# Kernel optimization log

Measured on AMD Instinct MI355X. Metric: run time of the kernel, lower is better.

Reference implementation:

```python
import jax
import jax.numpy as jnp
from jax import lax

D_MODEL = 1024
BATCH = 8
SEQ = 2048
DEPTH = 1
DEC_BATCH = 32
DEC_SEQ = 1
PAST_LEN = 16384
PAGE_SIZE = 128

EPS = 1e-6
GDN_HEADS = 8
GDN_DK = 128
GDN_DV = 128
CONV_W = 4
GDN_CHUNK = 64
MLA_HEADS = 8
Q_LORA = 512
KV_LORA = 512
NOPE_DIM = 128
ROPE_DIM = 64
V_DIM = 128
ROPE_THETA = 10000.0
Q_BLOCK = 128
MLA_SCALE = (NOPE_DIM + ROPE_DIM) ** -0.5
D_FF = 4 * D_MODEL
QKV_WIDTH = GDN_HEADS * (2 * GDN_DK + GDN_DV)
Z_WIDTH = GDN_HEADS * GDN_DV
LATENT_WIDTH = KV_LORA + ROPE_DIM
GATE_WIDTH = 2 * D_MODEL
OFF_Z = QKV_WIDTH
OFF_BETA = OFF_Z + Z_WIDTH
OFF_DECAY = OFF_BETA + GDN_HEADS
OFF_QDOWN = OFF_DECAY + GDN_HEADS
OFF_KVDOWN = OFF_QDOWN + Q_LORA
OFF_GATES = OFF_KVDOWN + LATENT_WIDTH
IN_WIDTH = OFF_GATES + GATE_WIDTH
IN_SPLITS = (OFF_Z, OFF_BETA, OFF_DECAY, OFF_QDOWN, OFF_KVDOWN, OFF_GATES)


def rms_norm(x, g):
    xf = x.astype(jnp.float32)
    y = xf * lax.rsqrt(jnp.mean(jnp.square(xf), axis=-1, keepdims=True) + EPS)
    return (y * g.astype(jnp.float32)).astype(x.dtype)


def l2_normalize(x):
    xf = x.astype(jnp.float32)
    return xf * lax.rsqrt(jnp.sum(jnp.square(xf), axis=-1, keepdims=True) + EPS)


def apply_rope(x, pos):
    inv = jnp.power(ROPE_THETA, -jnp.arange(0, ROPE_DIM, 2, dtype=jnp.float32) / ROPE_DIM)
    ang = pos.astype(jnp.float32)[:, None] * inv[None, :]
    cos, sin = jnp.cos(ang), jnp.sin(ang)
    if x.ndim == 4:
        cos, sin = cos[:, None, :], sin[:, None, :]
    xf = x.astype(jnp.float32)
    x1, x2 = xf[..., :ROPE_DIM // 2], xf[..., ROPE_DIM // 2:]
    return jnp.concatenate([x1 * cos - x2 * sin, x1 * sin + x2 * cos], axis=-1).astype(x.dtype)


def causal_conv(buf, x, w):
    xpad = jnp.concatenate([buf.astype(x.dtype), x], axis=1)
    t = x.shape[1]
    y = xpad[:, 0:t] * w[0]
    for i in range(1, CONV_W):
        y = y + xpad[:, i:i + t] * w[i]
    return jax.nn.silu(y), xpad[:, -(CONV_W - 1):]


def gdn_inputs(qkv_raw, b, a, conv_buf, conv_w, a_log, dt_bias):
    bsz, t = qkv_raw.shape[:2]
    qkv, new_buf = causal_conv(conv_buf, qkv_raw, conv_w)
    q, k, v = jnp.split(qkv, [GDN_HEADS * GDN_DK, 2 * GDN_HEADS * GDN_DK], axis=-1)
    q = l2_normalize(q.reshape(bsz, t, GDN_HEADS, GDN_DK)) * (GDN_DK ** -0.5)
    k = l2_normalize(k.reshape(bsz, t, GDN_HEADS, GDN_DK))
    v = v.reshape(bsz, t, GDN_HEADS, GDN_DV).astype(jnp.float32)
    beta = jax.nn.sigmoid(b.astype(jnp.float32))
    g = -jnp.exp(a_log.astype(jnp.float32)) * jax.nn.softplus(
        a.astype(jnp.float32) + dt_bias.astype(jnp.float32))
    return q, k, v, g, beta, new_buf


def gdn_chunked(q, k, v, g, beta, s0):
    bsz, t, h, dk = q.shape
    dv = v.shape[-1]
    n = t // GDN_CHUNK

    def to_chunks(arr):
        return jnp.moveaxis(arr, 1, 2).reshape(bsz, h, n, GDN_CHUNK, *arr.shape[3:])

    q, k, v, g, beta = (to_chunks(arr) for arr in (q, k, v, g, beta))
    G = jnp.cumsum(g, axis=-1)
    idx = jnp.arange(GDN_CHUNK)
    incl = idx[:, None] >= idx[None, :]
    strict = idx[:, None] > idx[None, :]
    diff = G[..., :, None] - G[..., None, :]
    decay = jnp.where(incl, jnp.exp(jnp.where(incl, diff, 0.0)), 0.0)
    kb = k * beta[..., None]
    vb = v * beta[..., None]
    L = jnp.where(strict, jnp.einsum('bhnid,bhnjd->bhnij', kb, k) * decay, 0.0)
    rhs = jnp.concatenate([vb, kb * jnp.exp(G)[..., None]], axis=-1)
    sol = lax.linalg.triangular_solve(L, rhs, left_side=True, lower=True, unit_diagonal=True)
    u0, w = sol[..., :dv], sol[..., dv:]
    aqk = jnp.einsum('bhnid,bhnjd->bhnij', q, k) * decay
    qg = q * jnp.exp(G)[..., None]
    kd = k * jnp.exp(G[..., -1:] - G)[..., None]
    g_end = jnp.exp(G[..., -1])
    xs = tuple(jnp.moveaxis(arr, 2, 0) for arr in (u0, w, qg, aqk, kd, g_end))

    def step(s, inp):
        u0_n, w_n, qg_n, aqk_n, kd_n, g_end_n = inp
        u = u0_n - jnp.einsum('bhik,bhkv->bhiv', w_n, s)
        o = jnp.einsum('bhik,bhkv->bhiv', qg_n, s) + jnp.einsum('bhij,bhjv->bhiv', aqk_n, u)
        s = g_end_n[..., None, None] * s + jnp.einsum('bhik,bhiv->bhkv', kd_n, u)
        return s, o

    s, o = lax.scan(step, s0.astype(jnp.float32), xs)
    o = jnp.moveaxis(o, 0, 2).reshape(bsz, h, t, dv)
    return jnp.moveaxis(o, 1, 2), s


def gdn_recurrent(q, k, v, g, beta, s0):
    xs = tuple(jnp.moveaxis(arr, 1, 0) for arr in (q, k, v, g, beta))

    def step(s, inp):
        q_t, k_t, v_t, g_t, b_t = inp
        s = jnp.exp(g_t)[..., None, None] * s
        u = b_t[..., None] * (v_t - jnp.einsum('bhk,bhkv->bhv', k_t, s))
        s = s + jnp.einsum('bhk,bhv->bhkv', k_t, u)
        return s, jnp.einsum('bhk,bhkv->bhv', q_t, s)

    s, o = lax.scan(step, s0.astype(jnp.float32), xs)
    return jnp.moveaxis(o, 0, 1), s


def gdn_output(o, z, gdn_norm):
    bsz, t = o.shape[:2]
    zf = z.reshape(bsz, t, GDN_HEADS, GDN_DV).astype(jnp.float32)
    y = rms_norm(o, gdn_norm) * jax.nn.silu(zf)
    return y.reshape(bsz, t, Z_WIDTH).astype(z.dtype)


def mla_queries_and_latent(q_down, kv_down, pos, q_a_norm, w_uq, kv_a_norm,
                           q_norm_nope, q_norm_rope, k_norm_rope):
    bsz, t = q_down.shape[:2]
    q = (rms_norm(q_down, q_a_norm) @ w_uq).reshape(bsz, t, MLA_HEADS, NOPE_DIM + ROPE_DIM)
    qn = rms_norm(q[..., :NOPE_DIM], q_norm_nope)
    qr = apply_rope(rms_norm(q[..., NOPE_DIM:], q_norm_rope), pos)
    c = rms_norm(kv_down[..., :KV_LORA], kv_a_norm)
    kr = apply_rope(rms_norm(kv_down[..., KV_LORA:], k_norm_rope), pos)
    return qn, qr, jnp.concatenate([c, kr], axis=-1)


def mla_keys(latent, w_uk, w_uv, k_norm_nope):
    bsz, s = latent.shape[:2]
    c = latent[..., :KV_LORA].astype(w_uk.dtype)
    kr = latent[..., KV_LORA:].astype(w_uk.dtype)
    kn = rms_norm((c @ w_uk).reshape(bsz, s, MLA_HEADS, NOPE_DIM), k_norm_nope)
    v = (c @ w_uv).reshape(bsz, s, MLA_HEADS, V_DIM)
    return kn, kr, v


def mla_scores(qn, qr, kn, kr):
    s = jnp.einsum('bqhd,bkhd->bhqk', qn, kn) + jnp.einsum('bqhr,bkr->bhqk', qr, kr)
    return s.astype(jnp.float32) * MLA_SCALE


def mla_prompt_attention(qn, qr, kn, kr, v):
    bsz, t = qn.shape[:2]
    nb = t // Q_BLOCK
    kpos = jnp.arange(t)

    def blocks(arr):
        return jnp.moveaxis(arr.reshape(bsz, nb, Q_BLOCK, *arr.shape[2:]), 1, 0)

    def attend(inp):
        qn_b, qr_b, i = inp
        s = mla_scores(qn_b, qr_b, kn, kr)
        qpos = i * Q_BLOCK + jnp.arange(Q_BLOCK)
        s = jnp.where(kpos[None, :] <= qpos[:, None], s, -jnp.inf)
        p = jax.nn.softmax(s, axis=-1).astype(v.dtype)
        return jnp.einsum('bhqk,bkhd->bqhd', p, v)

    o = lax.map(attend, (blocks(qn), blocks(qr), jnp.arange(nb)))
    return jnp.moveaxis(o, 0, 1).reshape(bsz, t, MLA_HEADS * V_DIM)


def partial_softmax(s, v):
    m = jnp.max(s, axis=-1)
    p = jnp.exp(s - m[..., None])
    acc = jnp.einsum('bhqk,bkhd->bhqd', p.astype(v.dtype), v).astype(jnp.float32)
    return m, jnp.sum(p, axis=-1), acc


def mla_sample_attention(qn, qr, new_latent, cache_l, page_table, w_uk, w_uv, k_norm_nope):
    bsz, t = qn.shape[:2]

    def page_block(phys):
        kn, kr, v = mla_keys(cache_l[phys], w_uk, w_uv, k_norm_nope)
        return partial_softmax(mla_scores(qn, qr, kn, kr), v)

    m_p, l_p, a_p = lax.map(page_block, page_table.T)
    kn, kr, v = mla_keys(new_latent, w_uk, w_uv, k_norm_nope)
    causal = jnp.tril(jnp.ones((t, t), dtype=bool))
    s = jnp.where(causal, mla_scores(qn, qr, kn, kr), -jnp.inf)
    m_s, l_s, a_s = partial_softmax(s, v)
    m = jnp.concatenate([m_p, m_s[None]], axis=0)
    l = jnp.concatenate([l_p, l_s[None]], axis=0)
    a = jnp.concatenate([a_p, a_s[None]], axis=0)
    wgt = jnp.exp(m - jnp.max(m, axis=0))
    o = jnp.sum(wgt[..., None] * a, axis=0) / jnp.sum(wgt * l, axis=0)[..., None]
    return jnp.moveaxis(o, 1, 2).reshape(bsz, t, MLA_HEADS * V_DIM).astype(qn.dtype)


def merge_and_mlp(x, y_a, y_b, gates, w_ya, w_yb, w_o, norm_mlp, w_up, w_down):
    g_a, g_b = jnp.split(jax.nn.sigmoid(gates), 2, axis=-1)
    x = x + (g_a * (y_a @ w_ya) + g_b * (y_b @ w_yb)) @ w_o
    h = jnp.square(jax.nn.relu(rms_norm(x, norm_mlp) @ w_up))
    return x + h @ w_down


def decoder_layer(x_p, x_s, cache_l, gdn_state_l, conv_state_l, page_table,
                  norm_mix, w_in, conv_w, a_log, dt_bias, gdn_norm,
                  q_a_norm, w_uq, kv_a_norm, w_uk, w_uv,
                  q_norm_nope, q_norm_rope, k_norm_nope, k_norm_rope,
                  w_ya, w_yb, w_o, norm_mlp, w_up, w_down):
    def run_group(x, pos, conv_buf, s0, gdn_core, mla_attend):
        qkv_raw, z, b, a, q_down, kv_down, gates = jnp.split(
            rms_norm(x, norm_mix) @ w_in, IN_SPLITS, axis=-1)
        q, k, v, g, beta, new_buf = gdn_inputs(qkv_raw, b, a, conv_buf, conv_w, a_log, dt_bias)
        o_a, s_new = gdn_core(q, k, v, g, beta, s0)
        y_a = gdn_output(o_a, z, gdn_norm)
        qn, qr, latent = mla_queries_and_latent(q_down, kv_down, pos, q_a_norm, w_uq, kv_a_norm,
                                                q_norm_nope, q_norm_rope, k_norm_rope)
        y_b = mla_attend(qn, qr, latent)
        y = merge_and_mlp(x, y_a, y_b, gates, w_ya, w_yb, w_o, norm_mlp, w_up, w_down)
        return y, latent, s_new, new_buf

    bp, tp = x_p.shape[:2]
    y_p, rows_p, s_p, buf_p = run_group(
        x_p, jnp.arange(tp),
        jnp.zeros((bp, CONV_W - 1, QKV_WIDTH), x_p.dtype),
        jnp.zeros((bp, GDN_HEADS, GDN_DK, GDN_DV), jnp.float32),
        gdn_chunked,
        lambda qn, qr, lat: mla_prompt_attention(qn, qr, *mla_keys(lat, w_uk, w_uv, k_norm_nope)))
    past_len = page_table.shape[1] * PAGE_SIZE
    y_s, rows_s, s_s, buf_s = run_group(
        x_s, past_len + jnp.arange(x_s.shape[1]),
        conv_state_l, gdn_state_l,
        gdn_recurrent,
        lambda qn, qr, lat: mla_sample_attention(qn, qr, lat, cache_l, page_table, w_uk, w_uv, k_norm_nope))
    return y_p, y_s, rows_p, s_p, buf_p, rows_s, s_s, buf_s


def setup_inputs(seed: int = 0) -> dict:
    key = jax.random.key(seed)
    k = jax.random.split(key, 32)
    f32 = jnp.float32
    n_pages = PAST_LEN // PAGE_SIZE
# ... rest of the reference not shown
```

## Files before the change

kernel.hip:

```cpp
#include <hip/hip_runtime.h>
#include <cstdio>
#include <cstdint>
namespace pg8 {
#define PG8_LAS __attribute__((address_space(3)))
typedef unsigned short bf16_t;
typedef short bf16x8 __attribute__((ext_vector_type(8)));
typedef float f32x4 __attribute__((ext_vector_type(4)));
typedef unsigned u32x4 __attribute__((ext_vector_type(4)));
constexpr int BM = 256, BK = 64, HALF = 128, HTB = HALF * BK * 2  , STAGE_BYTES = 8 * HTB, NXCD = 8, WGM = 8;

__host__ __device__ __forceinline__ int lds_byte(int r, int c) { const int st = (r >> 4) * 2 + (c >> 5), rr = r & 15, cc = c & 31, ob = rr * 64 + cc * 2; return st * 1024 + (ob ^ (((ob >> 9) & 1) << 5)); }
__host__ __device__ __forceinline__ void stage_rc(int b, int& R, int& C) { const int st = b / 1024, sb = b % 1024, swz = sb ^ (((sb >> 9) & 1) << 5); R = (st >> 1) * 16 + swz / 64; C = (st & 1) * 32 + (swz % 64) / 2; }
__host__ __device__ __forceinline__ int perm32(int rho) { const int n = rho >> 4, i = rho & 15; return 8 * (i >> 2) + 4 * n + (i & 3); }

struct Unit { int pm, pn; };
struct Gemm { const bf16_t* A; const bf16_t* Bt; int M, N, K; };

struct StaticOrder {
    int nM, nN, nwg, G, c;
    __host__ __device__ void init(int M, int N, int G_, int c_) { nM = M / BM; nN = N / BM; nwg = nM * nN; G = G_; c = c_; }
    __host__ __device__ bool next(int i, Unit& u) const {
        const long L = (long)i * G + c; if (L >= nwg) return false;
        int wgid = (int)L; { const int q = nwg / NXCD, r = nwg % NXCD, xcd = wgid % NXCD, off = wgid / NXCD; wgid = (xcd < r ? xcd * (q + 1) : r * (q + 1) + (xcd - r) * q) + off; }
        const int nig = WGM * nN, gid = wgid / nig, fm = gid * WGM, gsz = (nM - fm) < WGM ? (nM - fm) : WGM;
// ... 750 lines not shown
    __syncthreads();
}

__device__ __forceinline__ void p4_rows(const Args& A, int gw, int NGW, int lane) {
    unsigned char* ws = A.ws;
    const bf16* QP = (const bf16*)(ws + WS_QP); bf16* QP2 = (bf16*)(ws + WS_QP2); bf16* KN = (bf16*)(ws + WS_KN);
    const int hh = lane >> 3, l7 = lane & 7;
    for (int m = gw; m < MR; m += NGW) {
        const int pos = m < MP ? (m & (SEQ - 1)) : PAST;
#pragma unroll
        for (int which = 0; which < 2; ++which) {
            const bf16* src = which == 0 ? QP + (size_t)m * 1536 + 16 * lane : KN + (size_t)m * 1024 + 16 * lane;
            const float* gain = (which == 0 ? A.in[I_QNN] : A.in[I_KNN]) + 16 * l7;
            const v4u w0 = *(const v4u*)src, w1 = *(const v4u*)(src + 8);
            float v[16] = {lo16(w0.x), hi16(w0.x), lo16(w0.y), hi16(w0.y), lo16(w0.z), hi16(w0.z), lo16(w0.w), hi16(w0.w),
                           lo16(w1.x), hi16(w1.x), lo16(w1.y), hi16(w1.y), lo16(w1.z), hi16(w1.z), lo16(w1.w), hi16(w1.w)};
            float ss = 0.f;
#pragma unroll
            for (int e = 0; e < 16; ++e) ss += v[e] * v[e];
            ss += __shfl_xor(ss, 1); ss += __shfl_xor(ss, 2); ss += __shfl_xor(ss, 4);
            const float r = 1.f / sqrtf(ss * (1.f / 128.f) + EPS);
#pragma unroll
            for (int e = 0; e < 16; ++e) v[e] = v[e] * r * gain[e];
            v4u o0, o1; o0.x = pk2(v[0], v[1]); o0.y = pk2(v[2], v[3]); o0.z = pk2(v[4], v[5]); o0.w = pk2(v[6], v[7]);
            o1.x = pk2(v[8], v[9]); o1.y = pk2(v[10], v[11]); o1.z = pk2(v[12], v[13]); o1.w = pk2(v[14], v[15]);
            bf16* dst = which == 0 ? QP2 + (size_t)m * 1536 + hh * 192 + 16 * l7 : KN + (size_t)m * 1024 + 16 * lane;
            *(v4u*)dst = o0; *(v4u*)(dst + 8) = o1;
        }
        {
            const v4u w = *(const v4u*)(QP + (size_t)m * 1536 + 1024 + 8 * lane);
            float v[8] = {lo16(w.x), hi16(w.x), lo16(w.y), hi16(w.y), lo16(w.z), hi16(w.z), lo16(w.w), hi16(w.w)};
            float ss = 0.f;
#pragma unroll
            for (int e = 0; e < 8; ++e) ss += v[e] * v[e];
            ss += __shfl_xor(ss, 1); ss += __shfl_xor(ss, 2); ss += __shfl_xor(ss, 4);
            const float r = 1.f / sqrtf(ss * (1.f / 64.f) + EPS);
            float o[8];
#pragma unroll
            for (int e = 0; e < 8; ++e) { const float xn = v[e] * r * A.in[I_QNR][8 * l7 + e]; const float other = __shfl_xor(xn, 4);
                const float ang = (float)pos * ROPE_INV[8 * (l7 & 3) + e]; const float cs = cosf(ang), sn = sinf(ang);
                o[e] = (l7 < 4) ? xn * cs - other * sn : other * sn + xn * cs; }
            v4u ow; ow.x = pk2(o[0], o[1]); ow.y = pk2(o[2], o[3]); ow.z = pk2(o[4], o[5]); ow.w = pk2(o[6], o[7]);
            *(v4u*)(QP2 + (size_t)m * 1536 + hh * 192 + 128 + 8 * l7) = ow;
        }
    }
}
namespace att {
using s16x4 = __attribute__((ext_vector_type(4))) short;
using u32x4 = __attribute__((ext_vector_type(4))) unsigned;
constexpr int SHM_V = 16384, SHM_K = 16384, SHM_KR = 8192;
constexpr int OFF_V = 0, OFF_K = 2 * SHM_V, OFF_KR = OFF_K + 2 * SHM_K, OFF_WS = OFF_KR + 2 * SHM_KR, OFF_QR = OFF_WS + 2048;
constexpr float THR = 8.f;
#define KSWZ(row, colB) ((row) * 256 + ((colB) ^ (((row) & 7) << 4)))
#define KRSWZ(row, colB) ((row) * 128 + ((colB) ^ (((row) & 7) << 4)))
#define SBAR() __builtin_amdgcn_sched_barrier(0)
__device__ __forceinline__ unsigned cvtpk(float lo, float hi) { unsigned r; asm volatile("v_cvt_pk_bf16_f32 %0, %1, %2" : "=v"(r) : "v"(lo), "v"(hi)); return r; }
__device__ __forceinline__ void partialSM(f32x16& p0, f32x16& p1, float& m_reg, float& mn, float& alpha) {
    constexpr float C = MLA_SCALE * 1.4426950408889634f;
    float pmax = p0[0];
#pragma unroll
    for (int r = 1; r < 16; ++r) pmax = fmaxf(pmax, p0[r]);
#pragma unroll
    for (int r = 0; r < 16; ++r) pmax = fmaxf(pmax, p1[r]);
    { auto rr = __builtin_amdgcn_permlane32_swap(__float_as_uint(pmax), __float_as_uint(pmax), false, false);
      pmax = fmaxf(__uint_as_float(rr[0]), __uint_as_float(rr[1])); }
    if (__builtin_expect(__all(pmax - m_reg <= THR / MLA_SCALE), 1)) { mn = m_reg; alpha = 1.f; }
    else { mn = fmaxf(m_reg, pmax); alpha = __builtin_amdgcn_exp2f((m_reg - mn) * C); m_reg = mn; }
    const float mnC = -mn * C;
#pragma unroll
    for (int r = 0; r < 16; ++r) p0[r] = fmaf(p0[r], C, mnC);
#pragma unroll
    for (int r = 0; r < 16; ++r) p1[r] = fmaf(p1[r], C, mnC);
#pragma unroll
    for (int r = 0; r < 16; ++r) p0[r] = __builtin_amdgcn_exp2f(p0[r]);
}
__device__ __forceinline__ void finishSM(f32x16& p0, f32x16& p1, float alpha, float& l_reg, bf16x8& pa0, bf16x8& pa1, bf16x8& pa2, bf16x8& pa3) {
#pragma unroll
    for (int r = 0; r < 16; ++r) p1[r] = __builtin_amdgcn_exp2f(p1[r]);
    float ps = 0;
#pragma unroll
    for (int r = 0; r < 16; ++r) ps += p0[r];
#pragma unroll
    for (int r = 0; r < 16; ++r) ps += p1[r];
    { auto rr = __builtin_amdgcn_permlane32_swap(__float_as_uint(ps), __float_as_uint(ps), false, false);
      ps = __uint_as_float(rr[0]) + __uint_as_float(rr[1]); }
    l_reg = l_reg * alpha + ps;
#define PK4(P, BASE, OUT) do { unsigned a0 = cvtpk(P[BASE + 0], P[BASE + 1]), a1 = cvtpk(P[BASE + 2], P[BASE + 3]);   \
    unsigned b0 = cvtpk(P[BASE + 4], P[BASE + 5]), b1 = cvtpk(P[BASE + 6], P[BASE + 7]);                              \
    auto r0 = __builtin_amdgcn_permlane32_swap(a0, b0, false, false); auto r1 = __builtin_amdgcn_permlane32_swap(a1, b1, false, false); \
    u32x4 w = {r0[0], r1[0], r0[1], r1[1]}; OUT = *reinterpret_cast<bf16x8*>(&w); } while (0)
    PK4(p0, 0, pa0); PK4(p0, 8, pa1); PK4(p1, 0, pa2); PK4(p1, 8, pa3);
#undef PK4
}
__device__ __forceinline__ void qkt(f32x16& p0, f32x16& p1, LAS const unsigned char* Ks, LAS const unsigned char* KRs, const bf16x8* qr, LAS const unsigned char* qrl, int r32, int hi) {
    p0 = f32x16{}; p1 = f32x16{};
#pragma unroll
    for (int d0 = 0; d0 < 8; ++d0) { const int cb = (d0 * 16 + hi * 8) * 2;
        const bf16x8 b0 = *(LAS const bf16x8*)(Ks + KSWZ(r32, cb)), b1 = *(LAS const bf16x8*)(Ks + KSWZ(32 + r32, cb));
        p0 = MFMA32(b0, qr[d0], p0); p1 = MFMA32(b1, qr[d0], p1); if (d0 == 3 || d0 == 7) SBAR(); }
#pragma unroll
    for (int d0 = 0; d0 < 4; ++d0) { const int cb = (d0 * 16 + hi * 8) * 2;
        const bf16x8 b0 = *(LAS const bf16x8*)(KRs + KRSWZ(r32, cb)), b1 = *(LAS const bf16x8*)(KRs + KRSWZ(32 + r32, cb));
        const bf16x8 qq = *(LAS const bf16x8*)(qrl + d0 * 1024);
        p0 = MFMA32(b0, qq, p0); p1 = MFMA32(b1, qq, p1); }
}
__device__ __forceinline__ void cmask(f32x16& p0, f32x16& p1, int key0, int qpos, int hi) {
#pragma unroll
    for (int r = 0; r < 16; ++r) { const int k = key0 + crow(r, hi); if (k > qpos) p0[r] = -1e30f; if (k + 32 > qpos) p1[r] = -1e30f; }
}
__device__ __forceinline__ int v_st(int k, int c) { const int kk = (k & ~0xC) | ((k & 4) << 1) | ((k & 8) >> 1); return ((kk >> 3) * 4 + (c >> 5)) * 512 + ((kk & 7) * 32 + (c & 31)) * 2; }
__device__ __forceinline__ int v_rd_base(int lane) { return ((lane & 3) << 3) | (((lane >> 2) & 3) << 6) | (((lane >> 4) & 1) << 5) | (((lane >> 5) & 1) << 8); }
constexpr int v_rd_off(int d0, int ks, int half) { return d0 * 512 + ks * 4096 + half * 2048; }
template <int OFF> __device__ __forceinline__ s16x4 tr_read(int vb) {
    s16x4 r; asm volatile("ds_read_b64_tr_b16 %0, %1 offset:%2" : "=&v"(r) : "v"(vb), "i"(OFF) : "memory"); return r;
}
template <int D0> __device__ __forceinline__ void pv_one(f32x16& od, int vb, bf16x8 pa0, bf16x8 pa1, bf16x8 pa2, bf16x8 pa3) {
    const s16x4 l0 = tr_read<v_rd_off(D0, 0, 0)>(vb), h0 = tr_read<v_rd_off(D0, 0, 1)>(vb), l1 = tr_read<v_rd_off(D0, 1, 0)>(vb), h1 = tr_read<v_rd_off(D0, 1, 1)>(vb);
    const s16x4 l2 = tr_read<v_rd_off(D0, 2, 0)>(vb), h2 = tr_read<v_rd_off(D0, 2, 1)>(vb), l3 = tr_read<v_rd_off(D0, 3, 0)>(vb), h3 = tr_read<v_rd_off(D0, 3, 1)>(vb);
    asm volatile("s_waitcnt lgkmcnt(0)" ::: "memory"); SBAR();
#define PKV(L, H) (bf16x8){L[0], L[1], L[2], L[3], H[0], H[1], H[2], H[3]}
    od = MFMA32(pa0, PKV(l0, h0), od); od = MFMA32(pa1, PKV(l1, h1), od); od = MFMA32(pa2, PKV(l2, h2), od); od = MFMA32(pa3, PKV(l3, h3), od);
#undef PKV
}
__device__ __forceinline__ void pv_d0(f32x16* o, int vb, bf16x8 pa0, bf16x8 pa1, bf16x8 pa2, bf16x8 pa3) {
    pv_one<0>(o[0], vb, pa0, pa1, pa2, pa3); pv_one<1>(o[1], vb, pa0, pa1, pa2, pa3); pv_one<2>(o[2], vb, pa0, pa1, pa2, pa3); pv_one<3>(o[3], vb, pa0, pa1, pa2, pa3);
}
__device__ __forceinline__ void attn_block(const bf16* __restrict__ Qb, const bf16* __restrict__ Kh, const bf16* __restrict__ KRb, const bf16* __restrict__ Vh,
                                           bf16* __restrict__ Ob, int q0, LAS unsigned char* lds) {
    const int tid = threadIdx.x, wid = __builtin_amdgcn_readfirstlane(tid >> 6), lane = tid & 63, r32 = lane & 31, hi = lane >> 5;
    LAS unsigned char* V_lds = lds + OFF_V; LAS unsigned char* K_lds = lds + OFF_K; LAS unsigned char* KR_lds = lds + OFF_KR;
    LAS float* wsf = (LAS float*)(lds + OFF_WS) + wid * 64; LAS float* li_l = wsf; LAS float* al_l = wsf + 32;
    float m_reg = -1e30f, l_reg = 0; f32x16 o[4] = {}; bf16x8 qr[8];
    LAS unsigned char* qrl = lds + OFF_QR + wid * 4096 + lane * 16;
    { const char* Qw = (const char*)Qb + (size_t)wid * (32 * 1536 * 2); const unsigned qoff = (unsigned)(r32 * 1536 + hi * 8) * 2u;
#pragma unroll
      for (int d0 = 0; d0 < 8; ++d0) qr[d0] = *(const bf16x8*)(Qw + qoff + d0 * 32);
#pragma unroll
      for (int d0 = 0; d0 < 4; ++d0) *(LAS bf16x8*)(qrl + d0 * 1024) = *(const bf16x8*)(Qw + qoff + (8 + d0) * 32); }
    const int qpos = q0 + wid * 32 + r32;
    const int sr = tid >> 4, sc = (tid & 15) * 8, vst0 = v_st(sr, sc), vst1 = v_st(32 + sr, sc);
    const int krr = tid >> 3, krc = (tid & 7) * 8;
    const unsigned voff = (unsigned)(sr * 1024 + sc) * 2u, voffr = (unsigned)(krr * 64 + krc) * 2u;
    const int vb0 = (int)(uintptr_t)V_lds + v_rd_base(lane);
    bf16x8 vs0, vs1, ks0, ks1, krs;
#define SLOAD(k0) do { const char* kb_ = (const char*)Kh + (size_t)(k0) * 2048; const char* vb_ = (const char*)Vh + (size_t)(k0) * 2048; const char* rb_ = (const char*)KRb + (size_t)(k0) * 128; \
    vs0 = *(const bf16x8*)(vb_ + voff); vs1 = *(const bf16x8*)(vb_ + 65536 + voff); ks0 = *(const bf16x8*)(kb_ + voff); ks1 = *(const bf16x8*)(kb_ + 65536 + voff); \
    krs = *(const bf16x8*)(rb_ + voffr); } while (0)
#define SWRITE(b) do { *(LAS bf16x8*)(V_lds + (b) * SHM_V + vst0) = vs0; *(LAS bf16x8*)(V_lds + (b) * SHM_V + vst1) = vs1; const int kc = sc * 2; \
    *(LAS bf16x8*)(K_lds + (b) * SHM_K + KSWZ(sr, kc)) = ks0; *(LAS bf16x8*)(K_lds + (b) * SHM_K + KSWZ(32 + sr, kc)) = ks1; \
    *(LAS bf16x8*)(KR_lds + (b) * SHM_KR + KRSWZ(krr, krc * 2)) = krs; } while (0)
#define SWAIT() asm volatile("s_waitcnt vmcnt(0)" ::: "memory")
#define RESC(a) do { if (__any((a) < 1.f)) { if (hi == 0) al_l[r32] = (a); asm volatile("s_waitcnt lgkmcnt(0)" ::: "memory"); \
    _Pragma("unroll") for (int d = 0; d < 4; ++d) _Pragma("unroll") for (int r = 0; r < 16; ++r) o[d][r] *= al_l[crow(r, hi)]; } } while (0)
    f32x16 p0, p1; float mn, al; bf16x8 pa0, pa1, pa2, pa3;
    const int NT = (q0 + 256) / 64, NM = q0 / 64;
    SLOAD(0); SWAIT(); SWRITE(0); SLOAD(64); __syncthreads();
#pragma unroll 1
    for (int j = 0; j < NT; ++j) {
        const int bf = j & 1;
        SBAR(); qkt(p0, p1, K_lds + bf * SHM_K, KR_lds + bf * SHM_KR, qr, qrl, r32, hi); if (j >= NM) cmask(p0, p1, 64 * j, qpos, hi);
        partialSM(p0, p1, m_reg, mn, al); RESC(al);
        finishSM(p0, p1, al, l_reg, pa0, pa1, pa2, pa3); SBAR();
        if (j + 1 < NT) { SWAIT(); SWRITE(bf ^ 1); }
        if (j + 2 < NT) SLOAD((j + 2) * 64);
        SBAR();
        pv_d0(o, vb0 + bf * SHM_V, pa0, pa1, pa2, pa3);
        __syncthreads();
    }
    if (hi == 0) li_l[r32] = l_reg; asm volatile("s_waitcnt lgkmcnt(0)" ::: "memory");
    char* Ow = (char*)Ob + (size_t)wid * (32 * 1024 * 2);
    unsigned lofs = (unsigned)(4 * hi * 1024 + r32) * 2u; asm volatile("" : "+v"(lofs));
#pragma unroll
    for (int r = 0; r < 16; ++r) { const float rl = __builtin_amdgcn_rcpf(li_l[crow(r, hi)]);
#pragma unroll
        for (int d0 = 0; d0 < 4; ++d0) *(bf16*)(Ow + lofs + (unsigned)(((r & 3) + 8 * (r >> 2)) * 1024 + d0 * 32) * 2u) = (bf16)f2bf(o[d0][r] * rl); }
    __syncthreads();
#undef SLOAD
#undef SWRITE
#undef SWAIT
#undef RESC
}
}

constexpr int DP_CT = 0, DP_KR = 133120, DP_PT = 151552, DP_QK = 153728, DP_QR = 157824;
__device__ __forceinline__ void dec_tables(const Args& A, LAS unsigned char* lds, int j, int tid) {
    const bf16* Qrow = (const bf16*)(A.ws + WS_QP2) + (size_t)(MP + j) * 1536;
#pragma unroll
    for (int q = 0; q < 2; ++q) { const int idx = tid + 512 * q, h = idx >> 7, d = idx & 127; ((LAS float*)(lds + DP_QK))[idx] = bf2f(Qrow[h * 192 + d]) * A.in[I_KNN][d]; }
    { const int h = tid >> 6, e = tid & 63; ((LAS float*)(lds + DP_QR))[tid] = bf2f(Qrow[h * 192 + 128 + e]); }
}
__device__ __forceinline__ void dec_page(const Args& A, LAS unsigned char* lds, int unit, int tid, int lane, int wave) {
    unsigned char* ws = A.ws;
    const int phys = ((const int*)A.in[I_PT])[unit];
    const float* src = A.in[I_CACHE] + (size_t)phys * PAGE * LATW;
#pragma unroll 1
    for (int q0 = 0; q0 < 18; q0 += 6) {
        f32x4 va[6], vb[6];
#pragma unroll
        for (int q = 0; q < 6; ++q) { const int id = (q0 + q) * 512 + tid, row = id / 72, g = id % 72; const float* p = src + (size_t)row * LATW + 8 * g; va[q] = *(const f32x4*)p; vb[q] = *(const f32x4*)(p + 4); }
#pragma unroll
        for (int q = 0; q < 6; ++q) { const int id = (q0 + q) * 512 + tid, row = id / 72, g = id % 72;
            v4u o; o.x = pk2(va[q].x, va[q].y); o.y = pk2(va[q].z, va[q].w); o.z = pk2(vb[q].x, vb[q].y); o.w = pk2(vb[q].z, vb[q].w);
            if (g < 64) *(LAS v4u*)(lds + DP_CT + row * 1040 + g * 16) = o; else *(LAS v4u*)(lds + DP_KR + row * 144 + (g - 64) * 16) = o; }
    }
    __syncthreads();
    const int l31 = lane & 31, hi = lane >> 5, h = wave;
    float ssq[4] = {0.f, 0.f, 0.f, 0.f}, dot[4] = {0.f, 0.f, 0.f, 0.f};
    const bf16* WK = (const bf16*)(ws + WS_WKV);
    LAS const float* QK = (LAS const float*)(lds + DP_QK) + h * 128;
#pragma unroll 1
    for (int e = 0; e < 2; ++e) {
        f32x16 acc[2][4];
#pragma unroll
        for (int mt = 0; mt < 2; ++mt)
#pragma unroll
            for (int nt = 0; nt < 4; ++nt) acc[mt][nt] = f32x16{};
        const bf16* Ab = WK + (size_t)(h * 128 + 64 * e + l31) * 512 + 8 * hi;
        LAS const unsigned char* Bb = lds + DP_CT + l31 * 1040 + hi * 16;
#pragma unroll 2
        for (int ks = 0; ks < 32; ++ks) {
            const bf16x8 a0 = gl_ld8(Ab + 16 * ks), a1 = gl_ld8(Ab + 32 * 512 + 16 * ks);
            bf16x8 bq[4];
#pragma unroll
            for (int nt = 0; nt < 4; ++nt) bq[nt] = lds_ld8(Bb + nt * 32 * 1040 + ks * 32);
#pragma unroll
            for (int nt = 0; nt < 4; ++nt) { acc[0][nt] = MFMA32(a0, bq[nt], acc[0][nt]); acc[1][nt] = MFMA32(a1, bq[nt], acc[1][nt]); }
        }
#pragma unroll
        for (int mt = 0; mt < 2; ++mt)
#pragma unroll
            for (int g = 0; g < 4; ++g) { const f32x4 qv = *(LAS const f32x4*)(QK + 64 * e + 32 * mt + 8 * g + 4 * hi);
#pragma unroll
                for (int nt = 0; nt < 4; ++nt) {
                    const float x0 = acc[mt][nt][4 * g], x1 = acc[mt][nt][4 * g + 1], x2 = acc[mt][nt][4 * g + 2], x3 = acc[mt][nt][4 * g + 3];
                    ssq[nt] += x0 * x0 + x1 * x1 + x2 * x2 + x3 * x3; dot[nt] += x0 * qv.x + x1 * qv.y + x2 * qv.z + x3 * qv.w; } }
    }
#pragma unroll
    for (int nt = 0; nt < 4; ++nt) { ssq[nt] += __shfl_xor(ssq[nt], 32); dot[nt] += __shfl_xor(dot[nt], 32); }
    const float sn0 = dot[0] / sqrtf(ssq[0] * (1.f / 128.f) + EPS), sn1 = dot[1] / sqrtf(ssq[1] * (1.f / 128.f) + EPS);
    const float sn2 = dot[2] / sqrtf(ssq[2] * (1.f / 128.f) + EPS), sn3 = dot[3] / sqrtf(ssq[3] * (1.f / 128.f) + EPS);
    const float snA = hi ? sn2 : sn0, snB = hi ? sn3 : sn1;
    float s[2];
    LAS const float* QR = (LAS const float*)(lds + DP_QR) + h * 64;
#pragma unroll
    for (int u = 0; u < 2; ++u) { const int key = 32 * (2 * hi + u) + l31; float sr = 0.f;
#pragma unroll
        for (int c = 0; c < 8; ++c) { const v4u w = *(LAS const v4u*)(lds + DP_KR + key * 144 + c * 16); const f32x4 q0 = *(LAS const f32x4*)(QR + 8 * c), q1 = *(LAS const f32x4*)(QR + 8 * c + 4);
            sr += lo16(w.x) * q0.x + hi16(w.x) * q0.y + lo16(w.y) * q0.z + hi16(w.y) * q0.w + lo16(w.z) * q1.x + hi16(w.z) * q1.y + lo16(w.w) * q1.z + hi16(w.w) * q1.w; }
        s[u] = ((u ? snB : snA) + sr) * MLA_SCALE; }
    const float mx = wave_max(fmaxf(s[0], s[1]));
    const float p0 = __expf(s[0] - mx), p1 = __expf(s[1] - mx);
    const float lsum = wave_sum(p0 + p1);
    *(LAS bf16*)(lds + DP_PT + h * 272 + (32 * (2 * hi) + l31) * 2) = (bf16)f2bf(p0);
    *(LAS bf16*)(lds + DP_PT + h * 272 + (32 * (2 * hi + 1) + l31) * 2) = (bf16)f2bf(p1);
    if (lane == 0) { float* ml = (float*)(ws + WS_DML) + ((size_t)unit * 8 + h) * 2; ml[0] = mx; ml[1] = lsum; }
    __syncthreads();
    float* DA = (float*)(ws + WS_DACC) + (size_t)unit * 8 * 512;
#pragma unroll 1
    for (int t = 0; t < 2; ++t) { const int cb = 64 * wave + 32 * t + l31;
        f32x16 acc2 = {};
#pragma unroll 2
        for (int ks = 0; ks < 8; ++ks) {
            bf16x8 a = {0, 0, 0, 0, 0, 0, 0, 0};
            if (l31 < 8) a = lds_ld8(lds + DP_PT + l31 * 272 + (16 * ks + 8 * hi) * 2);
            bf16x8 bb;
#pragma unroll
            for (int jj = 0; jj < 8; ++jj) bb[jj] = (short)*(LAS const bf16*)(lds + DP_CT + (16 * ks + 8 * hi + jj) * 1040 + cb * 2);
            acc2 = MFMA32(a, bb, acc2);
        }
#pragma unroll
        for (int r = 0; r < 4; ++r) DA[(size_t)(r + 4 * hi) * 512 + cb] = acc2[r];
    }
    __syncthreads();
}
__device__ __forceinline__ void dec_combine(const Args& A, LAS unsigned char* lds, int unit, int tid, int lane, int wave) {
    unsigned char* ws = A.ws;
    const int j = unit >> 3, h = unit & 7, row = MP + j;
    const bf16* Qrow = (const bf16*)(ws + WS_QP2) + (size_t)row * 1536 + h * 192;
    const bf16* Krow = (const bf16*)(ws + WS_KN) + (size_t)row * 1024 + h * 128;
    const bf16* KRrow = (const bf16*)(ws + WS_KR) + (size_t)row * 64;
    const float snew = wave_sum(bf2f(Qrow[lane]) * bf2f(Krow[lane]) + bf2f(Qrow[lane + 64]) * bf2f(Krow[lane + 64]) + bf2f(Qrow[128 + lane]) * bf2f(KRrow[lane])) * MLA_SCALE;
    const float* ML = (const float*)(ws + WS_DML) + ((size_t)j * NPAGE * 8 + h) * 2;
    const float m0 = ML[(size_t)lane * 16], m1 = ML[(size_t)(lane + 64) * 16], l0 = ML[(size_t)lane * 16 + 1], l1 = ML[(size_t)(lane + 64) * 16 + 1];
    const float M = fmaxf(wave_max(fmaxf(m0, m1)), snew);
    const float wn = __expf(snew - M);
    const float den = wave_sum(__expf(m0 - M) * l0 + __expf(m1 - M) * l1) + wn;
    const float* DA = (const float*)(ws + WS_DACC) + ((size_t)j * NPAGE * 8 + h) * 512 + tid;
    float num = wn * bf2f(((const bf16*)(ws + WS_C))[(size_t)row * 512 + tid]);
#pragma unroll 4
    for (int p = 0; p < NPAGE; ++p) num += __expf(ML[(size_t)p * 16] - M) * DA[(size_t)p * 4096];
    LAS float* lat = (LAS float*)lds; LAS float* red = lat + 512;
    lat[tid] = num / den;
    __syncthreads();
    const int d = tid & 127, qt = tid >> 7;
    const float* Wv = A.in[I_WUV] + (size_t)(qt * 128) * 1024 + h * 128 + d;
    float part = 0.f;
#pragma unroll 8
    for (int c = 0; c < 128; ++c) part += lat[qt * 128 + c] * Wv[(size_t)c * 1024];
    red[tid] = part;
    __syncthreads();
    if (tid < 128) ((bf16*)(ws + WS_YB))[(size_t)row * 1024 + h * 128 + tid] = (bf16)f2bf(red[tid] + red[128 + tid] + red[256 + tid] + red[384 + tid]);
    __syncthreads();
}
#ifndef MK_SINGLE
#define MK_SINGLE 1
#endif
constexpr int N_PHASES = 12;
__global__ void __launch_bounds__(512, 2) mk_fwd(Args args) {
    extern __shared__ __attribute__((aligned(16))) unsigned char lds_raw[];
    LAS unsigned char* lds = (LAS unsigned char*)lds_raw;
    const int tid = threadIdx.x, lane = tid & 63, wave = __builtin_amdgcn_readfirstlane(tid >> 6);
    const int G = gridDim.x, bid = blockIdx.x;
    const int gw = bid * 8 + wave, NGW = G * 8, gtid = bid * 512 + tid, NGT = G * 512;
    volatile LAS unsigned* MISC = (volatile LAS unsigned*)(lds + MISC_OFF);
    if (tid < 32) MISC[tid] = 0u;
    __syncthreads();
    unsigned char* ws = args.ws;
#if MK_SINGLE
    XcdBarrier bar = xcd_barrier_post((unsigned*)(ws + WS_CTL) + 4096, MISC + 8);
#define GRID_BAR() xcd_barrier(bar)
#else
#define GRID_BAR() do {} while (0)
#endif
    const int lo = args.ph_lo, hi = args.ph_hi;
#ifndef PHASE_MASK
#define PHASE_MASK 0xFFFF
#endif
#define IN(k) (((PHASE_MASK >> (k)) & 1) && lo <= (k) && (k) < hi)
#define SEAM(k) do { if (IN(k) && IN((k) + 1)) GRID_BAR(); } while (0)

    if (IN(0)) {
        p0_prologue(args, lds, gw, NGW, wave, lane);
        for (int i = gtid; i < 32 * 2 * 3072; i += NGT) { const int c = i % 3072, r = (i / 3072) % 2, j = i / (2 * 3072);
            args.out[O_CSS + (size_t)(j * 3 + r) * 3072 + c] = args.in[I_SCONV][(size_t)(j * 3 + r + 1) * 3072 + c]; }
        __syncthreads();
    }
    SEAM(0);
    if (IN(1)) {
        pg8::Gemm g{(const pg8::bf16_t*)(ws + WS_XN), (const pg8::bf16_t*)(ws + WS_WIN), MPAD, NIN, 1024};
        pg8::StaticOrder S; S.init(MPAD, NIN, G, bid);
        EpiG1 E{(bf16*)(ws + WS_QKV), (bf16*)(ws + WS_Z), (bf16*)(ws + WS_QD), (bf16*)(ws + WS_KVD), (bf16*)(ws + WS_GATES), (float*)(ws + WS_SM)};
        pg8::gemm_phase<EpiG1, pg8::StaticOrder, true, true>(lds, g, S, E);
    }
    SEAM(1);
    if (IN(2)) {
        p2_rows(args, gw, NGW, lane);
        p2_conv_state(args, gtid, NGT);
    }
    SEAM(2);
    if (IN(3)) {
        { pg8::Gemm g{(const pg8::bf16_t*)(ws + WS_QD), (const pg8::bf16_t*)(ws + WS_WQ), MPAD, 1536, 512};
          pg8::StaticOrder S; S.init(MPAD, 1536, G, bid);
          EpiStore<0> E{(bf16*)(ws + WS_QP), 1536, 6, (bf16*)(ws + WS_QP), 1536};
          pg8::gemm_phase<EpiStore<0>, pg8::StaticOrder, true, true>(lds, g, S, E); }
        { pg8::Gemm g{(const pg8::bf16_t*)(ws + WS_C), (const pg8::bf16_t*)(ws + WS_WKV), MPAD, 2048, 512};
          pg8::StaticOrder S; S.init(MPAD, 2048, G, G - 1 - bid);
          EpiStore<0> E{(bf16*)(ws + WS_KN), 1024, 4, (bf16*)(ws + WS_V), 1024};
          pg8::gemm_phase<EpiStore<0>, pg8::StaticOrder, true, true>(lds, g, S, E); }
        for (int u = bid; u < 2048; u += G) gdn_a_unit(args, lds, u, tid, lane, wave);
        for (int u = bid; u < 256; u += G) gdn_r_unit(args, lds, u, tid, lane, wave);
    }
    SEAM(3);
    if (IN(4)) {
        p4_rows(args, gw, NGW, lane);
        for (int u = bid; u < 64; u += G) gdn_b_unit(args, lds, u, tid, lane, wave);
    }
    SEAM(4);
    if (IN(5)) {
#ifndef NO_ATT
        for (int u = bid; u < 256; u += G) {
            const int bh = u >> 2, pr = u & 3, b = bh >> 3, h = bh & 7;
#pragma unroll 1
            for (int s2 = 0; s2 < 2; ++s2) { const int qb = s2 ? 7 - pr : pr;
                att::attn_block((const bf16*)(ws + WS_QP2) + (size_t)(b * SEQ + 256 * qb) * 1536 + h * 192, (const bf16*)(ws + WS_KN) + (size_t)(b * SEQ) * 1024 + h * 128,
                                (const bf16*)(ws + WS_KR) + (size_t)(b * SEQ) * 64, (const bf16*)(ws + WS_V) + (size_t)(b * SEQ) * 1024 + h * 128,
                                (bf16*)(ws + WS_YB) + (size_t)(b * SEQ + 256 * qb) * 1024 + h * 128, 256 * qb, lds); }
        }
#endif
#ifndef NO_DEC
        for (int c = bid; c < 256; c += G) {
            __syncthreads();
            dec_tables(args, lds, c >> 3, tid);
            __syncthreads();
#pragma unroll 1
            for (int p = 0; p < 16; ++p) dec_page(args, lds, c * 16 + p, tid, lane, wave);
        }
#endif
    }
    SEAM(5);
    if (IN(6)) { for (int u = bid; u < 256; u += G) dec_combine(args, lds, u, tid, lane, wave); }
    SEAM(6);
    if (IN(7)) {
        pg8::StaticOrder S; S.init(MPAD, 1024, G, bid);
        { pg8::Gemm g{(const pg8::bf16_t*)(ws + WS_YA), (const pg8::bf16_t*)(ws + WS_WYA), MPAD, 1024, 1024};
          EpiMerge<1> E{(const bf16*)(ws + WS_GATES), (float*)(ws + WS_TF), (bf16*)(ws + WS_T)};
          pg8::gemm_phase<EpiMerge<1>, pg8::StaticOrder, true, true>(lds, g, S, E); }
        { pg8::Gemm g{(const pg8::bf16_t*)(ws + WS_YB), (const pg8::bf16_t*)(ws + WS_WYB), MPAD, 1024, 1024};
          EpiMerge<2> E{(const bf16*)(ws + WS_GATES), (float*)(ws + WS_TF), (bf16*)(ws + WS_T)};
          pg8::gemm_phase<EpiMerge<2>, pg8::StaticOrder, true, true>(lds, g, S, E); }
    }
    SEAM(7);
    if (IN(8)) {
        pg8::Gemm g{(const pg8::bf16_t*)(ws + WS_T), (const pg8::bf16_t*)(ws + WS_WO), MPAD, 1024, 1024};
        pg8::StaticOrder S; S.init(MPAD, 1024, G, bid);
        EpiRes<0> E{args.in[I_XP], args.in[I_XS], (float*)(ws + WS_X1), args.out};
        pg8::gemm_phase<EpiRes<0>, pg8::StaticOrder, true, true>(lds, g, S, E);
    }
    SEAM(8);
    if (IN(9)) {
        bf16* XN2 = (bf16*)(ws + WS_XN2); const float* X1 = (const float*)(ws + WS_X1);
        for (int m = gw; m < MPAD; m += NGW) {
            if (m < MR) rms_row_to_bf16(X1 + (size_t)m * 1024, args.in[I_NMLP], XN2 + (size_t)m * 1024, lane);
            else { v4u z = {0u, 0u, 0u, 0u}; *((v4u*)(XN2 + (size_t)m * 1024) + lane) = z; *((v4u*)(XN2 + (size_t)m * 1024) + 64 + lane) = z; }
        }
    }
    SEAM(9);
    if (IN(10)) {
        pg8::Gemm g{(const pg8::bf16_t*)(ws + WS_XN2), (const pg8::bf16_t*)(ws + WS_WUP), MPAD, 4096, 1024};
        pg8::StaticOrder S; S.init(MPAD, 4096, G, bid);
        EpiStore<1> E{(bf16*)(ws + WS_H), 4096, 16, (bf16*)(ws + WS_H), 4096};
        pg8::gemm_phase<EpiStore<1>, pg8::StaticOrder, true, true>(lds, g, S, E);
    }
    SEAM(10);
    if (IN(11)) {
        pg8::Gemm g{(const pg8::bf16_t*)(ws + WS_H), (const pg8::bf16_t*)(ws + WS_WDN), MPAD, 1024, 4096};
        pg8::StaticOrder S; S.init(MPAD, 1024, G, bid);
        EpiRes<1> E{args.in[I_XP], args.in[I_XS], (float*)(ws + WS_X1), args.out};
        pg8::gemm_phase<EpiRes<1>, pg8::StaticOrder, true, true>(lds, g, S, E);
    }
#undef IN
#undef SEAM
}

extern "C" void kernel_launch(void* const* d_in, const int* in_sizes, int n_in, void* d_out, int out_size, void* d_ws, size_t ws_size, hipStream_t stream) {
    static int grid = 0;
    if (grid == 0) {
        if (n_in != 27 || ws_size < WS_END) { fprintf(stderr, "kernel_launch: unexpected n_in %d or ws_size %zu (need %zu)\n", n_in, ws_size, (size_t)WS_END); grid = -1; return; }
        int dev = 0, cus = 0, per_cu = 0;
        if (hipGetDevice(&dev) != hipSuccess || hipDeviceGetAttribute(&cus, hipDeviceAttributeMultiprocessorCount, dev) != hipSuccess) { grid = -1; return; }
        if (hipFuncSetAttribute((const void*)mk_fwd, hipFuncAttributeMaxDynamicSharedMemorySize, LDS_BYTES) != hipSuccess) { fprintf(stderr, "kernel_launch: hipFuncSetAttribute failed\n"); grid = -1; return; }
        if (hipOccupancyMaxActiveBlocksPerMultiprocessor(&per_cu, (const void*)mk_fwd, 512, LDS_BYTES) != hipSuccess || per_cu < 1) fprintf(stderr, "kernel_launch: occupancy query says %d\n", per_cu);
        (void)hipGetLastError();
        grid = cus;
    }
    if (grid < 0) return;
    (void)hipMemsetAsync((char*)d_ws + WS_CTL, 0, CTL_BYTES, stream);
    Args a{};
    for (int i = 0; i < 27; ++i) a.in[i] = (const float*)d_in[i];
    a.out = (float*)d_out; a.ws = (unsigned char*)d_ws;
#if MK_SINGLE
    a.ph_lo = 0; a.ph_hi = N_PHASES;
    hipLaunchKernelGGL(mk_fwd, dim3(grid), dim3(512), LDS_BYTES, stream, a);
#else
    for (int p = 0; p < N_PHASES; ++p) { a.ph_lo = p; a.ph_hi = p + 1; hipLaunchKernelGGL(mk_fwd, dim3(grid), dim3(512), LDS_BYTES, stream, a); }
#endif
    const hipError_t le = hipPeekAtLastError();
    if (le != hipSuccess) fprintf(stderr, "kernel_launch: launch failed: %s\n", hipGetErrorName(le));
}
```

Before: 2.733 ms.

## Split decode rows into skinny split-K GEMM tiles and add dynamic work queues

The 32 decode-token rows are now handled by dedicated skinny split-K MFMA tiles that reduce through LDS with fused epilogues, so the big 256-row GEMMs no longer pad the decode rows up to MPAD. The merge, output, up and down projections now run over only the prompt rows. In phase 5, the gdn_b units, prefill attention blocks and decode pages are handed out through atomic work-queue counters instead of static striding. Decode pages are pulled in finer groups of two, and the attention query-block order is flipped so heavy blocks start first. The queue counters must be reset between launches, and the small pages add more dec_tables calls and atomics.

```diff
diff --git a/kernel.hip b/kernel.hip
--- a/kernel.hip
+++ b/kernel.hip
@@ -1076,6 +1076,53 @@
     if (tid < 128) ((bf16*)(ws + WS_YB))[(size_t)row * 1024 + h * 128 + tid] = (bf16)f2bf(red[tid] + red[128 + tid] + red[256 + tid] + red[384 + tid]);
     __syncthreads();
 }
+__device__ __forceinline__ f32x16 skinny_partial(const bf16* A, const bf16* Bt, int K, int n0, int wave, int lane) {
+    const int l31 = lane & 31, hi = lane >> 5, kw = K >> 3, k0 = wave * kw;
+    const bf16* ap = A + (size_t)l31 * K + k0 + 8 * hi; const bf16* bp = Bt + (size_t)(n0 + l31) * K + k0 + 8 * hi;
+    f32x16 acc = {};
+#pragma unroll 8
+    for (int ks = 0; ks < (kw >> 4); ++ks) acc = MFMA32(gl_ld8(ap + 16 * ks), gl_ld8(bp + 16 * ks), acc);
+    return acc;
+}
+__device__ __forceinline__ void skinny_put(LAS float* red, const f32x16& acc, int wave, int lane) {
+    const int l31 = lane & 31, hi = lane >> 5;
+#pragma unroll
+    for (int r = 0; r < 16; ++r) red[(wave * 32 + crow(r, hi)) * 32 + l31] = acc[r];
+}
+__device__ __forceinline__ void skinny_get(LAS const float* red, int tid, float& v0, float& v1) {
+    v0 = 0.f; v1 = 0.f;
+#pragma unroll
+    for (int w = 0; w < 8; ++w) { v0 += red[w * 1024 + tid * 2]; v1 += red[w * 1024 + tid * 2 + 1]; }
+}
+template <int MODE> __device__ __forceinline__ void skinny_tile(const Args& A, LAS unsigned char* lds, int tile, int tid, int lane, int wave) {
+    unsigned char* ws = A.ws; const int n0 = tile * 32;
+    LAS float* red = (LAS float*)lds; LAS float* red2 = red + 8192;
+    if (MODE == 0) {
+        skinny_put(red, skinny_partial((const bf16*)(ws + WS_YA) + (size_t)MP * 1024, (const bf16*)(ws + WS_WYA), 1024, n0, wave, lane), wave, lane);
+        skinny_put(red2, skinny_partial((const bf16*)(ws + WS_YB) + (size_t)MP * 1024, (const bf16*)(ws + WS_WYB), 1024, n0, wave, lane), wave, lane);
+    } else if (MODE == 1) skinny_put(red, skinny_partial((const bf16*)(ws + WS_T) + (size_t)MP * 1024, (const bf16*)(ws + WS_WO), 1024, n0, wave, lane), wave, lane);
+    else if (MODE == 2) skinny_put(red, skinny_partial((const bf16*)(ws + WS_XN2) + (size_t)MP * 1024, (const bf16*)(ws + WS_WUP), 1024, n0, wave, lane), wave, lane);
+    else skinny_put(red, skinny_partial((const bf16*)(ws + WS_H) + (size_t)MP * 4096, (const bf16*)(ws + WS_WDN), 4096, n0, wave, lane), wave, lane);
+    __syncthreads();
+    float v0, v1; skinny_get(red, tid, v0, v1);
+    const int row = tid >> 4, col = n0 + 2 * (tid & 15); const size_t grow = (size_t)(MP + row);
+    if (MODE == 0) {
+        float u0, u1; skinny_get(red2, tid, u0, u1);
+        const bf16* g = (const bf16*)(ws + WS_GATES) + grow * 2048 + col;
+        const float t0 = bf2f(g[0]) * v0 + bf2f(g[1024]) * u0, t1 = bf2f(g[1]) * v1 + bf2f(g[1025]) * u1;
+        *(unsigned*)((bf16*)(ws + WS_T) + grow * 1024 + col) = pk2(t0, t1);
+    } else if (MODE == 1) {
+        const float* x = A.in[I_XS] + (size_t)row * 1024 + col; float* o = (float*)(ws + WS_X1) + grow * 1024 + col;
+        o[0] = x[0] + v0; o[1] = x[1] + v1;
+    } else if (MODE == 2) {
+        const float a = fmaxf(v0, 0.f), b = fmaxf(v1, 0.f);
+        *(unsigned*)((bf16*)(ws + WS_H) + grow * 4096 + col) = pk2(a * a, b * b);
+    } else {
+        const float* x = (const float*)(ws + WS_X1) + grow * 1024 + col; float* o = A.out + O_YS + (size_t)row * 1024 + col;
+        o[0] = x[0] + v0; o[1] = x[1] + v1;
+    }
+    __syncthreads();
+}
 #ifndef MK_SINGLE
 #define MK_SINGLE 1
 #endif
@@ -1135,48 +1182,47 @@
         for (int u = bid; u < 256; u += G) gdn_r_unit(args, lds, u, tid, lane, wave);
     }
     SEAM(3);
-    if (IN(4)) {
-        p4_rows(args, gw, NGW, lane);
-        for (int u = bid; u < 64; u += G) gdn_b_unit(args, lds, u, tid, lane, wave);
-    }
+    if (IN(4)) { p4_rows(args, gw, NGW, lane); }
     SEAM(4);
     if (IN(5)) {
-#ifndef NO_ATT
-        for (int u = bid; u < 256; u += G) {
+        constexpr int PG = 2, NGRP = 4096 / PG;
+        unsigned* qctr = (unsigned*)(ws + WS_CTL) + 64;
+#define PULL(k) ({ __syncthreads(); if (tid == 0) MISC[0] = atomicAdd(qctr + 64 * (k), 1u); __syncthreads(); (int)MISC[0]; })
+        for (int it = PULL(0); it < 64; it = PULL(0)) gdn_b_unit(args, lds, it, tid, lane, wave);
+        for (int u = PULL(1); u < 256; u = PULL(1)) {
             const int bh = u >> 2, pr = u & 3, b = bh >> 3, h = bh & 7;
 #pragma unroll 1
-            for (int s2 = 0; s2 < 2; ++s2) { const int qb = s2 ? 7 - pr : pr;
+            for (int s2 = 0; s2 < 2; ++s2) { const int qb = s2 ? pr : 7 - pr;
                 att::attn_block((const bf16*)(ws + WS_QP2) + (size_t)(b * SEQ + 256 * qb) * 1536 + h * 192, (const bf16*)(ws + WS_KN) + (size_t)(b * SEQ) * 1024 + h * 128,
                                 (const bf16*)(ws + WS_KR) + (size_t)(b * SEQ) * 64, (const bf16*)(ws + WS_V) + (size_t)(b * SEQ) * 1024 + h * 128,
                                 (bf16*)(ws + WS_YB) + (size_t)(b * SEQ + 256 * qb) * 1024 + h * 128, 256 * qb, lds); }
         }
-#endif
-#ifndef NO_DEC
-        for (int c = bid; c < 256; c += G) {
-            __syncthreads();
-            dec_tables(args, lds, c >> 3, tid);
+        for (int g = PULL(2); g < NGRP; g = PULL(2)) {
+            dec_tables(args, lds, (g * PG) >> 7, tid);
             __syncthreads();
 #pragma unroll 1
-            for (int p = 0; p < 16; ++p) dec_page(args, lds, c * 16 + p, tid, lane, wave);
-        }
-#endif
+            for (int p = 0; p < PG; ++p) dec_page(args, lds, g * PG + p, tid, lane, wave);
+        }
+#undef PULL
     }
     SEAM(5);
     if (IN(6)) { for (int u = bid; u < 256; u += G) dec_combine(args, lds, u, tid, lane, wave); }
     SEAM(6);
     if (IN(7)) {
-        pg8::StaticOrder S; S.init(MPAD, 1024, G, bid);
-        { pg8::Gemm g{(const pg8::bf16_t*)(ws + WS_YA), (const pg8::bf16_t*)(ws + WS_WYA), MPAD, 1024, 1024};
+        for (int t = bid; t < 32; t += G) skinny_tile<0>(args, lds, t, tid, lane, wave);
+        pg8::StaticOrder S; S.init(MP, 1024, G, bid);
+        { pg8::Gemm g{(const pg8::bf16_t*)(ws + WS_YA), (const pg8::bf16_t*)(ws + WS_WYA), MP, 1024, 1024};
           EpiMerge<1> E{(const bf16*)(ws + WS_GATES), (float*)(ws + WS_TF), (bf16*)(ws + WS_T)};
           pg8::gemm_phase<EpiMerge<1>, pg8::StaticOrder, true, true>(lds, g, S, E); }
-        { pg8::Gemm g{(const pg8::bf16_t*)(ws + WS_YB), (const pg8::bf16_t*)(ws + WS_WYB), MPAD, 1024, 1024};
+        { pg8::Gemm g{(const pg8::bf16_t*)(ws + WS_YB), (const pg8::bf16_t*)(ws + WS_WYB), MP, 1024, 1024};
           EpiMerge<2> E{(const bf16*)(ws + WS_GATES), (float*)(ws + WS_TF), (bf16*)(ws + WS_T)};
           pg8::gemm_phase<EpiMerge<2>, pg8::StaticOrder, true, true>(lds, g, S, E); }
     }
     SEAM(7);
     if (IN(8)) {
-        pg8::Gemm g{(const pg8::bf16_t*)(ws + WS_T), (const pg8::bf16_t*)(ws + WS_WO), MPAD, 1024, 1024};
-        pg8::StaticOrder S; S.init(MPAD, 1024, G, bid);
+        for (int t = bid; t < 32; t += G) skinny_tile<1>(args, lds, t, tid, lane, wave);
+        pg8::Gemm g{(const pg8::bf16_t*)(ws + WS_T), (const pg8::bf16_t*)(ws + WS_WO), MP, 1024, 1024};
+        pg8::StaticOrder S; S.init(MP, 1024, G, bid);
         EpiRes<0> E{args.in[I_XP], args.in[I_XS], (float*)(ws + WS_X1), args.out};
         pg8::gemm_phase<EpiRes<0>, pg8::StaticOrder, true, true>(lds, g, S, E);
     }
@@ -1190,15 +1236,17 @@
     }
     SEAM(9);
     if (IN(10)) {
-        pg8::Gemm g{(const pg8::bf16_t*)(ws + WS_XN2), (const pg8::bf16_t*)(ws + WS_WUP), MPAD, 4096, 1024};
-        pg8::StaticOrder S; S.init(MPAD, 4096, G, bid);
+        for (int t = bid; t < 128; t += G) skinny_tile<2>(args, lds, t, tid, lane, wave);
+        pg8::Gemm g{(const pg8::bf16_t*)(ws + WS_XN2), (const pg8::bf16_t*)(ws + WS_WUP), MP, 4096, 1024};
+        pg8::StaticOrder S; S.init(MP, 4096, G, bid);
         EpiStore<1> E{(bf16*)(ws + WS_H), 4096, 16, (bf16*)(ws + WS_H), 4096};
         pg8::gemm_phase<EpiStore<1>, pg8::StaticOrder, true, true>(lds, g, S, E);
     }
     SEAM(10);
     if (IN(11)) {
-        pg8::Gemm g{(const pg8::bf16_t*)(ws + WS_H), (const pg8::bf16_t*)(ws + WS_WDN), MPAD, 1024, 4096};
-        pg8::StaticOrder S; S.init(MPAD, 1024, G, bid);
+        for (int t = bid; t < 32; t += G) skinny_tile<3>(args, lds, t, tid, lane, wave);
+        pg8::Gemm g{(const pg8::bf16_t*)(ws + WS_H), (const pg8::bf16_t*)(ws + WS_WDN), MP, 1024, 4096};
+        pg8::StaticOrder S; S.init(MP, 1024, G, bid);
         EpiRes<1> E{args.in[I_XP], args.in[I_XS], (float*)(ws + WS_X1), args.out};
         pg8::gemm_phase<EpiRes<1>, pg8::StaticOrder, true, true>(lds, g, S, E);
     }
```

After: 2.368 ms. 1.15x faster.
